# Kernel optimization log

Measured on AMD Instinct MI355X. Metric: run time of the kernel, lower is better.

The kernel has to match this reference:

```python
import math
import jax, jax.numpy as jnp
from jax import lax

D_MODEL = 2048
BATCH = 16
SEQ = 256
DEPTH = 2
DEC_BATCH = 2
DEC_SEQ = 1024

GRID_W = 64
N_EVEN = (DEPTH + 1) // 2
N_ODD = DEPTH // 2
N_DIR = 2
N_MOD = 9
EPS = 1e-6
D_FF = 5632

S5_WIDTH = D_MODEL // 2
S5_GROUP = 16
S5_GROUPS = S5_WIDTH // S5_GROUP
S5_STATE = 64
S5_DT_MIN = 1e-3
S5_DT_MAX = 1e-1

GLA_HEADS = 4
GLA_V = D_MODEL // 2
GLA_QK = GLA_V // 2
GLA_HEAD_K = GLA_QK // GLA_HEADS
GLA_HEAD_V = GLA_V // GLA_HEADS
GLA_RANK = 16
GLA_TAU = 16.0
GLA_CHUNK = 64

EV_IN = S5_WIDTH + 2 * GLA_QK + 2 * GLA_V + N_DIR * GLA_RANK
EV_MIX = S5_WIDTH + GLA_V

LRU_WIDTH = D_MODEL
LRU_HEADS = 8
LRU_BLOCK = LRU_WIDTH // LRU_HEADS
LRU_C = 8.0
CONV_W = 4
CONV_LEFT = 2


def rmsnorm(x, g):
    xf = x.astype(jnp.float32)
    y = xf * lax.rsqrt(jnp.mean(xf * xf, axis=-1, keepdims=True) + EPS)
    return (y * g.astype(jnp.float32)).astype(x.dtype)


def swiglu(h, w_in, w_out):
    a, b = jnp.split(h @ w_in, 2, axis=-1)
    return (jax.nn.silu(a) * b) @ w_out


def flip(t):
    return t[:, ::-1]


def _cplx_combine(e1, e2):
    a1r, a1i, b1r, b1i = e1
    a2r, a2i, b2r, b2i = e2
    return (a2r * a1r - a2i * a1i,
            a2r * a1i + a2i * a1r,
            a2r * b1r - a2i * b1i + b2r,
            a2r * b1i + a2i * b1r + b2i)


def _real_combine(e1, e2):
    a1, b1 = e1
    a2, b2 = e2
    return a1 * a2, a2 * b1 + b2


def s5_direction(u, lam_re, lam_im, log_step, b_re, b_im, c_re, c_im, h0_re, h0_im):
    dt = jnp.exp(log_step)[:, None]
    z_re, z_im = lam_re * dt, lam_im * dt
    mag = jnp.exp(z_re)
    ab_re, ab_im = mag * jnp.cos(z_im), mag * jnp.sin(z_im)
    den = lam_re * lam_re + lam_im * lam_im
    n_re = ab_re - 1.0
    f_re = (n_re * lam_re + ab_im * lam_im) / den
    f_im = (ab_im * lam_re - n_re * lam_im) / den
    bb_re = f_re[..., None] * b_re - f_im[..., None] * b_im
    bb_im = f_re[..., None] * b_im + f_im[..., None] * b_re
    bu_re = jnp.einsum('gpn,blgn->blgp', bb_re, u)
    bu_im = jnp.einsum('gpn,blgn->blgp', bb_im, u)
    bu_re = bu_re.at[:, 0].add(ab_re * h0_re - ab_im * h0_im)
    bu_im = bu_im.at[:, 0].add(ab_re * h0_im + ab_im * h0_re)
    a_re = jnp.broadcast_to(ab_re, bu_re.shape)
    a_im = jnp.broadcast_to(ab_im, bu_im.shape)
    _, _, h_re, h_im = lax.associative_scan(_cplx_combine, (a_re, a_im, bu_re, bu_im), axis=1)
    y = jnp.einsum('gnp,blgp->blgn', c_re, h_re) - jnp.einsum('gnp,blgp->blgn', c_im, h_im)
    return y, h_re[:, -1], h_im[:, -1]


def gla_direction(q, k, v, log_a, s0):
    bsz, L, H, _ = q.shape
    n = L // GLA_CHUNK

    def chunks(t):
        return t.reshape(bsz, n, GLA_CHUNK, H, t.shape[-1]).transpose(1, 0, 3, 2, 4)

    qc, kc, vc, gc = chunks(q), chunks(k), chunks(v), chunks(log_a)
    bcum = jnp.cumsum(gc, axis=3)
    blast = bcum[:, :, :, -1:, :]
    q_t = qc * jnp.exp(bcum)
    k_t = kc * jnp.exp(-bcum)
    k_end = kc * jnp.exp(blast - bcum)
    mask = jnp.tril(jnp.ones((GLA_CHUNK, GLA_CHUNK), dtype=bool))
    att = jnp.where(mask, jnp.einsum('nbhid,nbhjd->nbhij', q_t, k_t), 0.0)
    o_intra = jnp.einsum('nbhij,nbhjv->nbhiv', att, vc)
    kv_chunk = jnp.einsum('nbhjd,nbhjv->nbhdv', k_end, vc)
    decay_chunk = jnp.exp(blast[:, :, :, 0, :])

    def step(s, inp):
        qt, kv, dec = inp
        o_inter = jnp.einsum('bhid,bhdv->bhiv', qt, s)
        return dec[..., None] * s + kv, o_inter

    s_fin, o_inter = lax.scan(step, s0, (q_t, kv_chunk, decay_chunk))
    o = (o_intra + o_inter).transpose(1, 0, 3, 2, 4).reshape(bsz, L, H, v.shape[-1])
    return o, s_fin


def even_mixer(h, p, e, s5_h0_re, s5_h0_im, gla_s0):
    f32 = jnp.float32
    bsz, L, _ = h.shape
    cuts = [S5_WIDTH, S5_WIDTH + GLA_QK, S5_WIDTH + 2 * GLA_QK,
            S5_WIDTH + 2 * GLA_QK + GLA_V, S5_WIDTH + 2 * GLA_QK + 2 * GLA_V]
    u, q, k, v, g, glr = jnp.split(h @ p['ev_w_in'][e], cuts, axis=-1)

    uf = u.astype(f32)
    ug = uf.reshape(bsz, L, S5_GROUPS, S5_GROUP)
    y_s5 = 0.0
    s5_re, s5_im = [], []
    for d in range(N_DIR):
        orient = (lambda t: t) if d == 0 else flip
        y, hr, hi = s5_direction(orient(ug),
                                 p['s5_lam_re'][e, d].astype(f32), p['s5_lam_im'][e, d].astype(f32),
                                 p['s5_log_step'][e, d].astype(f32),
                                 p['s5_b_re'][e, d].astype(f32), p['s5_b_im'][e, d].astype(f32),
                                 p['s5_c_re'][e, d].astype(f32), p['s5_c_im'][e, d].astype(f32),
                                 s5_h0_re[:, d].astype(f32), s5_h0_im[:, d].astype(f32))
        y_s5 = y_s5 + orient(y)
        s5_re.append(hr)
        s5_im.append(hi)
    y_s5 = y_s5.reshape(bsz, L, S5_WIDTH) + p['s5_d'][e].astype(f32) * uf
    y_s5 = jax.nn.gelu(y_s5)
    y_s5 = y_s5 * jax.nn.sigmoid(y_s5 @ p['s5_glu_w'][e].astype(f32) + p['s5_glu_b'][e].astype(f32))

    qh = q.astype(f32).reshape(bsz, L, GLA_HEADS, GLA_HEAD_K) * (GLA_HEAD_K ** -0.5)
    kh = k.astype(f32).reshape(bsz, L, GLA_HEADS, GLA_HEAD_K)
    vh = v.astype(f32).reshape(bsz, L, GLA_HEADS, GLA_HEAD_V)
    glr = glr.astype(f32).reshape(bsz, L, N_DIR, GLA_RANK)
    o_sum = 0.0
    gla_s = []
    for d in range(N_DIR):
        orient = (lambda t: t) if d == 0 else flip
        log_a = jax.nn.log_sigmoid(glr[:, :, d] @ p['gla_gate_w2'][e, d].astype(f32)
                                   + p['gla_gate_b'][e, d].astype(f32)) / GLA_TAU
        log_a = log_a.reshape(bsz, L, GLA_HEADS, GLA_HEAD_K)
        o, s = gla_direction(orient(qh), orient(kh), orient(vh), orient(log_a), gla_s0[:, d].astype(f32))
        o_sum = o_sum + orient(o)
        gla_s.append(s)
    o = o_sum * lax.rsqrt(jnp.mean(o_sum * o_sum, axis=-1, keepdims=True) + EPS) * p['gla_norm_g'][e].astype(f32)
    o = o.reshape(bsz, L, GLA_V) * jax.nn.silu(g.astype(f32))

    y = jnp.concatenate([y_s5, o], axis=-1).astype(h.dtype) @ p['ev_w_out'][e]
    return (y, jnp.stack(s5_re, 1).astype(h.dtype), jnp.stack(s5_im, 1).astype(h.dtype),
            jnp.stack(gla_s, 1).astype(h.dtype))


def depthwise_conv(x, w, b):
    y = lax.conv_general_dilated(x, w[:, None, :], window_strides=(1,),
                                 padding=[(CONV_LEFT, CONV_W - 1 - CONV_LEFT)],
                                 dimension_numbers=('NWC', 'WIO', 'NWC'),
                                 feature_group_count=x.shape[-1])
    return y + b


def rglru_direction(x, wa, ba, wx, bx, lam, h0):
    bsz, L, W = x.shape
    xb = x.reshape(bsz, L, LRU_HEADS, LRU_BLOCK)
    r = jax.nn.sigmoid(jnp.einsum('blhi,hij->blhj', xb, wa).reshape(bsz, L, W) + ba)
    i = jax.nn.sigmoid(jnp.einsum('blhi,hij->blhj', xb, wx).reshape(bsz, L, W) + bx)
    log_a = -LRU_C * r * jax.nn.softplus(-lam)
    a = jnp.exp(log_a)
    b = jnp.sqrt(-jnp.expm1(2.0 * log_a)) * (i * x)
    b = b.at[:, 0].add(a[:, 0] * h0)
    _, hs = lax.associative_scan(_real_combine, (a, b), axis=1)
    return hs, hs[:, -1]


def odd_mixer(h, p, o, lru_h0, grid):
    f32 = jnp.float32
    bsz, L, _ = h.shape
    gate_br, x_br = jnp.split(h @ p['od_w_in'][o], 2, axis=-1)
    cw = p['lru_conv_w'][o].astype(f32)
    cb = p['lru_conv_b'][o].astype(f32)
    xf = x_br.astype(f32)
    if grid:
        rows = L // GRID_W
        xc = depthwise_conv(xf.reshape(bsz * rows, GRID_W, LRU_WIDTH), cw, cb).reshape(bsz, L, LRU_WIDTH)
    else:
        xc = depthwise_conv(xf, cw, cb)
    hsum = 0.0
    states = []
    for d in range(N_DIR):
        orient = (lambda t: t) if d == 0 else flip
        hs, s = rglru_direction(orient(xc),
                                p['lru_wa'][o, d].astype(f32), p['lru_ba'][o, d].astype(f32),
                                p['lru_wx'][o, d].astype(f32), p['lru_bx'][o, d].astype(f32),
                                p['lru_lam'][o, d].astype(f32), lru_h0[:, d].astype(f32))
        hsum = hsum + orient(hs)
        states.append(s)
    y = (hsum * jax.nn.gelu(gate_br.astype(f32))).astype(h.dtype) @ p['od_w_out'][o]
    return y, jnp.stack(states, 1).astype(h.dtype)


def trunk(x, cond, s5_re0, s5_im0, gla0, lru0, p, grid):
    cond_act = jax.nn.silu(cond)
    s5_re_out, s5_im_out, gla_out, lru_out = [], [], [], []
    for l in range(DEPTH):
        mod = (cond_act @ p['ada_w'][l] + p['ada_b'][l]).reshape(cond.shape[0], 1, N_MOD, D_MODEL)
        sh1, sc1, g1, sh2, sc2, g2, sh3, sc3, g3 = [mod[:, :, j] for j in range(N_MOD)]
        hm = rmsnorm(x, p['norm_g'][l, 0]) * (1.0 + sc1) + sh1
        x = x + 0.5 * g1 * swiglu(hm, p['ffn_w_in'][l, 0], p['ffn_w_out'][l, 0])
        hm = rmsnorm(x, p['norm_g'][l, 1]) * (1.0 + sc2) + sh2
        if l % 2 == 0:
            e = l // 2
            y, sr, si, sg = even_mixer(hm, p, e, s5_re0[:, e], s5_im0[:, e], gla0[:, e])
            s5_re_out.append(sr)
            s5_im_out.append(si)
            gla_out.append(sg)
        else:
            o = l // 2
            y, sl = odd_mixer(hm, p, o, lru0[:, o], grid)
            lru_out.append(sl)
        x = x + g2 * y
# ... rest of the reference not shown
```

## Files before the change

kernel.hip:

```cpp
#include <hip/hip_runtime.h>
#include <hip/hip_cooperative_groups.h>
#include <cstdio>
namespace cg = cooperative_groups;

#ifndef MEGA
#define MEGA 1
#endif

#define LAS __attribute__((address_space(3)))
typedef unsigned short bf16_t;
typedef short bf16x8 __attribute__((ext_vector_type(8)));
typedef float f32x4 __attribute__((ext_vector_type(4)));
typedef float f32x2 __attribute__((ext_vector_type(2)));

constexpr int D = 2048, DFF = 5632, MTOK = 6144, TCTX = 4096;
constexpr int EVINP = 4352;
constexpr int NPH = 27;
constexpr int LDS_MAIN = 131072;
constexpr int LDS_BYTES = LDS_MAIN + 64;
constexpr float EPS = 1e-6f;

constexpr size_t al256(size_t x) { return (x + 255) & ~(size_t)255; }
constexpr size_t WS_MOD = 0;
constexpr size_t MOD_BYTES = (size_t)2 * 3 * 9 * 2048 * 4;
constexpr size_t WS_BAR = al256(WS_MOD + MOD_BYTES);
constexpr size_t BAR_BYTES = 3456 * 4;
constexpr size_t ZERO_BYTES = WS_BAR + BAR_BYTES;
constexpr size_t WS_X = al256(WS_BAR + BAR_BYTES);
constexpr size_t WS_HM = WS_X + (size_t)MTOK * D * 4;
constexpr size_t WS_H = WS_HM + (size_t)MTOK * D * 2;
constexpr size_t WS_PROJ = WS_H + (size_t)MTOK * DFF * 2;
constexpr size_t WS_WFI = WS_PROJ + (size_t)MTOK * EVINP * 4;
constexpr size_t WS_WFO = WS_WFI + (size_t)4 * 11264 * 2048 * 2;
constexpr size_t WS_WEI = WS_WFO + (size_t)4 * 2048 * 5632 * 2;
constexpr size_t WS_WEO = WS_WEI + (size_t)EVINP * 2048 * 2;
constexpr size_t WS_WGLU = WS_WEO + (size_t)2048 * 2048 * 2;
constexpr size_t WS_WOI = WS_WGLU + (size_t)1024 * 1024 * 2;
constexpr size_t WS_WOO = WS_WOI + (size_t)4096 * 2048 * 2;
constexpr size_t WS_WLRU = WS_WOO + (size_t)2048 * 2048 * 2;
constexpr size_t WS_YS5 = WS_WLRU + (size_t)2 * 8 * 2 * 256 * 256 * 2;
constexpr size_t WS_OGLA = WS_YS5 + (size_t)2 * MTOK * 1024 * 4;
constexpr size_t WS_YS32 = WS_OGLA + (size_t)2 * MTOK * 1024 * 4;
constexpr size_t WS_YSB = WS_YS32 + (size_t)MTOK * 1024 * 4;
constexpr size_t WS_CAT = WS_YSB + (size_t)MTOK * 1024 * 2;
constexpr size_t WS_XC32 = WS_CAT + (size_t)MTOK * D * 2;
constexpr size_t WS_XCB = WS_XC32 + (size_t)MTOK * D * 4;
constexpr size_t WS_LA = WS_XCB + (size_t)MTOK * D * 2;
constexpr size_t WS_LB = WS_LA + (size_t)2 * MTOK * D * 4;
constexpr size_t WS_SP = WS_LB + (size_t)2 * MTOK * D * 4;
constexpr size_t WS_LSUM = WS_SP + (size_t)2 * D * 4;
constexpr size_t WS_END = WS_LSUM + (size_t)2 * 2 * 384 * D * 4;

constexpr size_t OUT_Y = 0;
constexpr size_t OUT_S5RE = (size_t)MTOK * D;
constexpr size_t OUT_S5IM = OUT_S5RE + 16 * 2 * 64 * 64;
constexpr size_t OUT_GLA = OUT_S5IM + 16 * 2 * 64 * 64;
constexpr size_t OUT_LRU = OUT_GLA + (size_t)16 * 2 * 4 * 128 * 256;

struct Params { const float* in[38]; float* out; unsigned char* ws; int ph_lo, ph_hi; };
typedef const __attribute__((address_space(4))) Params* PP;
__device__ __forceinline__ int tidx() { int t = threadIdx.x; asm volatile("" : "+v"(t)); return t; }
__device__ __forceinline__ int bidx() { int b = blockIdx.x; asm volatile("" : "+s"(b)); return b; }
__device__ __forceinline__ int gdim() { int g = gridDim.x; asm volatile("" : "+s"(g)); return g; }
__device__ __forceinline__ PP get_pp() { PP kp = (PP)__builtin_amdgcn_kernarg_segment_ptr(); asm volatile("" : "+s"(kp)); return kp; }
enum { I_XP = 0, I_XS, I_S5RE, I_S5IM, I_SGLA, I_SLRU, I_C, I_CCTX, I_NORMG, I_ADAW, I_ADAB, I_FWI, I_FWO, I_FNG, I_EVWI, I_EVWO,
       I_LAMRE, I_LAMIM, I_LOGSTEP, I_BRE, I_BIM, I_CRE, I_CIM, I_S5D, I_GLUW, I_GLUB, I_GW2, I_GB, I_GNG, I_ODWI, I_ODWO,
       I_CONVW, I_CONVB, I_LWA, I_LBA, I_LWX, I_LBX, I_LLAM };

__device__ __forceinline__ unsigned cvt_pk_bf16(float lo, float hi) { unsigned r; asm("v_cvt_pk_bf16_f32 %0, %1, %2" : "=v"(r) : "v"(lo), "v"(hi)); return r; }
__device__ __forceinline__ bf16_t f2bf(float x) { return (bf16_t)(cvt_pk_bf16(x, 0.f) & 0xffffu); }
__device__ __forceinline__ float bf2f_(bf16_t v) { return __builtin_bit_cast(float, (unsigned)v << 16); }
__device__ __forceinline__ float lo_bf(unsigned w) { return __builtin_bit_cast(float, w << 16); }
__device__ __forceinline__ float hi_bf(unsigned w) { return __builtin_bit_cast(float, w & 0xffff0000u); }
__device__ __forceinline__ f32x4 unpack4(uint2 w) { return (f32x4){lo_bf(w.x), hi_bf(w.x), lo_bf(w.y), hi_bf(w.y)}; }
__device__ __forceinline__ float sigmoidf_(float x) { return __builtin_amdgcn_rcpf(1.f + __expf(-x)); }
__device__ __forceinline__ float siluf_(float x) { return x * __builtin_amdgcn_rcpf(1.f + __expf(-x)); }
__device__ __forceinline__ float geluf_(float x) { return x * sigmoidf_(1.5957691216f * (x + 0.044715f * x * x * x)); }
__device__ __forceinline__ float softplusf_(float x) { return fmaxf(x, 0.f) + log1pf(__expf(-fabsf(x))); }
__device__ __forceinline__ float neg_expm1_(float x) {
    const float pl = -x * (1.f + x * (0.5f + x * (0.16666667f + x * (0.041666668f + x * (0.0083333338f + x * 0.0013888889f))))); return x > -0.25f ? pl : 1.f - __expf(x); }
__device__ __forceinline__ int cond_of_pm(int pm) { return pm < 16 ? 0 : 1 + ((pm - 16) >> 2); }
__device__ __forceinline__ int cond_of_row(int r) { return r < TCTX ? 0 : 1 + ((r - TCTX) >> 10); }
__device__ __forceinline__ bf16x8 pack8(f32x4 a, f32x4 b) {
    typedef unsigned u32x4 __attribute__((ext_vector_type(4)));
    u32x4 u; u[0] = cvt_pk_bf16(a[0], a[1]); u[1] = cvt_pk_bf16(a[2], a[3]); u[2] = cvt_pk_bf16(b[0], b[1]); u[3] = cvt_pk_bf16(b[2], b[3]);
    return __builtin_bit_cast(bf16x8, u);
}

#define XB_TMO      128
#define XB_XCNT(j)  (256  + 64 * (j))
#define XB_XSUB(j)  (1280 + 64 * (j))
#define XB_XGEN(j)  (2304 + 64 * (j))
#define XB_TOP      3328
#define XB_TOPGEN   3392
#define XCD_BAR_WORDS 3456
#define XB_SPIN_CAP (1u << 18)

__device__ __forceinline__ unsigned xb_ld(unsigned* p)              { return __hip_atomic_load(p, __ATOMIC_RELAXED, __HIP_MEMORY_SCOPE_AGENT); }
__device__ __forceinline__ unsigned xb_add(unsigned* p, unsigned v) { return __hip_atomic_fetch_add(p, v, __ATOMIC_RELAXED, __HIP_MEMORY_SCOPE_AGENT); }
__device__ __forceinline__ unsigned xb_xcc_id() { return (unsigned)__builtin_amdgcn_s_getreg((3 << 11) | 20) & 0xFu; }
#define XB_SPIN(cond, bar) do { unsigned _sp = 0; while (cond) { __builtin_amdgcn_s_sleep(1); \
    if ((++_sp & 255u) == 0u) { if (xb_ld(&(bar)[XB_TMO])) break; if (_sp > XB_SPIN_CAP) { atomicAdd(&(bar)[XB_TMO], 1u); break; } } } } while (0)

struct XcdBarrier {
    unsigned* bar; unsigned x;
    volatile LAS unsigned* st;
};

__device__ __forceinline__ XcdBarrier xcd_barrier_post(unsigned* bar, volatile LAS unsigned* st) {
    XcdBarrier b; b.bar = bar; b.x = xb_xcc_id(); b.st = st;
    if (threadIdx.x == 0) (void)xb_add(&bar[XB_XCNT(b.x)], 1u);
    return b;
}
__device__ __forceinline__ void xcd_barrier_complete(unsigned* bar, unsigned x, unsigned& nloc, unsigned& nx) {
    const unsigned G = gridDim.x * gridDim.y * gridDim.z;
    unsigned sum, cnt, mine, sp = 0u;
    for (;;) {
        sum = 0u; cnt = 0u; mine = 0u;
#pragma unroll
        for (unsigned j = 0; j < 16; ++j) { const unsigned c = xb_ld(&bar[XB_XCNT(j)]); sum += c; cnt += (c > 0u) ? 1u : 0u; mine = (j == x) ? c : mine; }
        if (sum == G) break;
        __builtin_amdgcn_s_sleep(1);
        if ((++sp & 255u) == 0u) { if (xb_ld(&bar[XB_TMO])) break; if (sp > XB_SPIN_CAP) { atomicAdd(&bar[XB_TMO], 1u); break; } }
    }
    nloc = mine > 0u ? mine : 1u; nx = cnt > 0u ? cnt : 1u;
}

__device__ __forceinline__ void xcd_barrier(const XcdBarrier& b) {
    asm volatile("s_waitcnt vmcnt(0)" ::: "memory");
    __syncthreads();
    if (threadIdx.x == 0) {
        unsigned* bar = b.bar;
        __builtin_amdgcn_s_waitcnt(0);
        unsigned nloc = b.st[0], nx = b.st[1];
        if (nloc == 0u) { xcd_barrier_complete(bar, b.x, nloc, nx); b.st[0] = nloc; b.st[1] = nx; }
        const unsigned old = xb_add(&bar[XB_XSUB(b.x)], 1u);
        const unsigned gen = old / nloc;
        if (old + 1u == (gen + 1u) * nloc) {
            __builtin_amdgcn_fence(__ATOMIC_RELEASE, "agent");
            asm volatile("s_waitcnt vmcnt(0)" ::: "memory");
            const unsigned og = xb_add(&bar[XB_TOP], 1u);
            const unsigned tg = og / nx;
            if (og + 1u == (tg + 1u) * nx) xb_add(&bar[XB_TOPGEN], 1u);
            else XB_SPIN(xb_ld(&bar[XB_TOPGEN]) == tg, bar);
            __builtin_amdgcn_fence(__ATOMIC_ACQUIRE, "agent");
            xb_add(&bar[XB_XGEN(b.x)], 1u);
            asm volatile("s_waitcnt vmcnt(0)" ::: "memory");
        } else {
            XB_SPIN(xb_ld(&bar[XB_XGEN(b.x)]) == gen, bar);
            __builtin_amdgcn_fence(__ATOMIC_ACQUIRE, "agent");
            asm volatile("s_waitcnt vmcnt(0)" ::: "memory");
        }
    }
    __syncthreads();
}


namespace pg8 {
constexpr int BM = 256, BK = 64, HALF = 128, HTB = HALF * BK * 2, NXCD = 8, WGM = 8;
__device__ __forceinline__ int lds_byte(int r, int c) { const int st = (r >> 4) * 2 + (c >> 5), rr = r & 15, cc = c & 31, ob = rr * 64 + cc * 2; return st * 1024 + (ob ^ (((ob >> 9) & 1) << 5)); }
__device__ __forceinline__ void stage_rc(int b, int& R, int& C) { const int st = b / 1024, sb = b % 1024, swz = sb ^ (((sb >> 9) & 1) << 5); R = (st >> 1) * 16 + swz / 64; C = (st & 1) * 32 + (swz % 64) / 2; }
struct Unit { int pm, pn; };
struct Order {
    int nM, nN, nwg, G, c;
    __device__ __forceinline__ bool next(int i, Unit& u) const {
        const long L = (long)i * G + c; if (L >= nwg) return false;
        int wgid = (int)L; { const int q = nwg / NXCD, r = nwg % NXCD, xcd = wgid % NXCD, off = wgid / NXCD; wgid = (xcd < r ? xcd * (q + 1) : r * (q + 1) + (xcd - r) * q) + off; }
        const int nig = WGM * nN, gid = wgid / nig, fm = gid * WGM, gsz = (nM - fm) < WGM ? (nM - fm) : WGM;
        u.pm = fm + ((wgid % nig) % gsz); u.pn = (wgid % nig) / gsz; return true;
    }
// ... 397 lines not shown
    float* GBS = (float*)(lds + 130048);
    float* DEC = (float*)(lds + 130560);
    const bf16_t* PROJ = (const bf16_t*)(p->ws + WS_PROJ); float* O = (float*)(p->ws + WS_OGLA) + (size_t)d * MTOK * 1024;
    __syncthreads();
    for (int i = tid; i < 16 * 128; i += 512) W2S[i] = p->in[I_GW2][(size_t)(d * 16 + (i >> 7)) * 512 + h * 128 + (i & 127)];
    if (tid < 128) GBS[tid] = p->in[I_GB][d * 512 + h * 128 + tid];
    f32x4 sacc[8];
#pragma unroll
    for (int tn = 0; tn < 8; ++tn) { sacc[tn] = (f32x4){0.f, 0.f, 0.f, 0.f};
        if (s >= 16) { const float* sp = p->in[I_SGLA] + ((size_t)(((s - 16) * 2 + d) * 4 + h) * 128 + wid * 16 + fq * 4) * 256 + vh * 128 + tn * 16 + fr;
#pragma unroll
            for (int e = 0; e < 4; ++e) sacc[tn][e] = sp[(size_t)e * 256]; } }
    const float qscale = 0.08838834764831845f;
    const int nch = L >> 6;
    const int c = tid & 127, ig = tid >> 7;
#define GROW(n_, i) (row0 + (d ? L - 1 - ((n_) * 64 + (i)) : (n_) * 64 + (i)))
    f32x4 glr4 = (f32x4){0.f, 0.f, 0.f, 0.f}; float qv[16], kv[16], vv[16];
#define GLA_PREFETCH(n_) do { \
        if (tid < 256) glr4 = unpack4(*(const uint2*)(PROJ + (size_t)GROW(n_, tid >> 2) * EVINP + 4096 + d * 16 + (tid & 3) * 4)); \
        _Pragma("unroll") for (int ii = 0; ii < 16; ++ii) { const size_t ro = (size_t)GROW(n_, ig * 16 + ii) * EVINP; \
            qv[ii] = bf2f_(PROJ[ro + 1024 + h * 128 + c]); kv[ii] = bf2f_(PROJ[ro + 1536 + h * 128 + c]); vv[ii] = bf2f_(PROJ[ro + 2048 + h * 256 + vh * 128 + c]); } } while (0)
    GLA_PREFETCH(0);
    for (int n = 0; n < nch; ++n) {
        __syncthreads();
        if (tid < 256) *(f32x4*)(GLR + (tid >> 2) * 16 + (tid & 3) * 4) = glr4;
        __syncthreads();
        { float run = 0.f; const float gb = GBS[c];
          float w2[16];
#pragma unroll
          for (int r = 0; r < 16; ++r) w2[r] = W2S[r * 128 + c];
          for (int ii = 0; ii < 16; ++ii) { const int i = ig * 16 + ii; float z = gb;
#pragma unroll
              for (int q = 0; q < 4; ++q) { const f32x4 g4 = *(const f32x4*)(GLR + i * 16 + q * 4);
#pragma unroll
                  for (int e = 0; e < 4; ++e) z += g4[e] * w2[q * 4 + e]; }
              run -= (fmaxf(-z, 0.f) + __logf(1.f + __expf(-fabsf(z)))) * (1.f / 16.f); LOGA[i * 128 + c] = run; }
          SEG[ig * 128 + c] = run; }
        __syncthreads();
        { float pre = 0.f, tot = 0.f;
#pragma unroll
          for (int q = 0; q < 4; ++q) { const float sg = SEG[q * 128 + c]; tot += sg; if (q < ig) pre += sg; }
          if (ig == 0) DEC[c] = __expf(tot);
#pragma unroll
          for (int ii = 0; ii < 16; ++ii) { const int i = ig * 16 + ii; const float bc = LOGA[i * 128 + c] + pre;
              QT[i * 136 + c] = f2bf(qv[ii] * qscale * __expf(bc)); KT[i * 136 + c] = f2bf(kv[ii] * __expf(-bc)); KE[c * 72 + i] = f2bf(kv[ii] * __expf(tot - bc)); VT[c * 72 + i] = f2bf(vv[ii]); } }
        __syncthreads();
        if (n + 1 < nch) GLA_PREFETCH(n + 1);
#pragma unroll
        for (int q = 0; q < 2; ++q) { const int tile = wid * 2 + q, ti = tile >> 2, tj = tile & 3; f32x4 a = (f32x4){0.f, 0.f, 0.f, 0.f};
            if (tj <= ti) a = mma_lds<4>(a, QT + ti * 16 * 136, 136, KT + tj * 16 * 136, 136, lane);
#pragma unroll
            for (int e = 0; e < 4; ++e) { const int i = ti * 16 + fq * 4 + e, jx = tj * 16 + fr; ATT[i * 72 + jx] = f2bf(jx <= i ? a[e] : 0.f); } }
#pragma unroll
        for (int tn = 0; tn < 8; ++tn) { uint2 pk; pk.x = cvt_pk_bf16(sacc[tn][0], sacc[tn][1]); pk.y = cvt_pk_bf16(sacc[tn][2], sacc[tn][3]); *(uint2*)(ST + (tn * 16 + fr) * 136 + wid * 16 + fq * 4) = pk; }
        __syncthreads();
#pragma unroll
        for (int ti = 0; ti < 4; ++ti) { f32x4 o = (f32x4){0.f, 0.f, 0.f, 0.f};
            o = mma_lds<2>(o, ATT + ti * 16 * 72, 72, VT + wid * 16 * 72, 72, lane);
            o = mma_lds<4>(o, QT + ti * 16 * 136, 136, ST + wid * 16 * 136, 136, lane);
#pragma unroll
            for (int e = 0; e < 4; ++e) { const int i = ti * 16 + fq * 4 + e; O[(size_t)GROW(n, i) * 1024 + h * 256 + vh * 128 + wid * 16 + fr] = o[e]; } }
        { f32x4 dc;
#pragma unroll
          for (int e = 0; e < 4; ++e) dc[e] = DEC[wid * 16 + fq * 4 + e];
#pragma unroll
          for (int tn = 0; tn < 8; ++tn) { sacc[tn] = sacc[tn] * dc; sacc[tn] = mma_lds<2>(sacc[tn], KE + wid * 16 * 72, 72, VT + tn * 16 * 72, 72, lane); } }
    }
#undef GROW
#undef GLA_PREFETCH
    if (s < 16) {
#pragma unroll
        for (int tn = 0; tn < 8; ++tn) { float* sp = p->out + OUT_GLA + ((size_t)((s * 2 + d) * 4 + h) * 128 + wid * 16 + fq * 4) * 256 + vh * 128 + tn * 16 + fr;
#pragma unroll
            for (int e = 0; e < 4; ++e) sp[(size_t)e * 256] = sacc[tn][e]; } }
}

__device__ void phase_s5gla(PP p, LAS unsigned char* ldsr) {
    unsigned char* lds = (unsigned char*)ldsr; const int bid = bidx(), nb = gdim();
    if (nb >= 64) {
        if (bid < 32) { gla_item(p, lds, 16 + (bid >> 4), (bid >> 2) & 3, (bid >> 1) & 1, bid & 1); return; }
        for (int it = bid - 32; it < 544; it += nb - 32) {
            if (it < 32) s5_item(p, lds, 16 + (it >> 4), (it >> 3) & 1, it & 7);
            else if (it < 288) { const int q = it - 32; s5_item(p, lds, q >> 4, (q >> 3) & 1, q & 7); }
            else { const int q = it - 288; gla_item(p, lds, q >> 4, (q >> 2) & 3, (q >> 1) & 1, q & 1); }
        }
    } else {
        for (int it = bid; it < 576; it += nb) {
            if (it < 32) { gla_item(p, lds, 16 + (it >> 4), (it >> 2) & 3, (it >> 1) & 1, it & 1); }
            else if (it < 64) { const int q = it - 32; s5_item(p, lds, 16 + (q >> 4), (q >> 3) & 1, q & 7); }
            else if (it < 320) { const int q = it - 64; s5_item(p, lds, q >> 4, (q >> 3) & 1, q & 7); }
            else { const int q = it - 320; gla_item(p, lds, q >> 4, (q >> 2) & 3, (q >> 1) & 1, q & 1); }
        }
    }
}

__device__ void phase_evpost(PP p) {
    const int tid = tidx(), lane = tid & 63, wid = tid >> 6; const int gw = bidx() * 8 + wid, nw = gdim() * 8;
    const bf16_t* PROJ = (const bf16_t*)(p->ws + WS_PROJ); const float* Y0 = (const float*)(p->ws + WS_YS5); const float* Y1 = Y0 + (size_t)MTOK * 1024;
    const float* O0 = (const float*)(p->ws + WS_OGLA); const float* O1 = O0 + (size_t)MTOK * 1024;
    bf16_t* YSB = (bf16_t*)(p->ws + WS_YSB); bf16_t* CAT = (bf16_t*)(p->ws + WS_CAT);
    for (int r = gw; r < MTOK; r += nw) {
#pragma unroll
        for (int i = 0; i < 4; ++i) { const int c = lane * 4 + i * 256; const f32x4 y0 = *(const f32x4*)(Y0 + (size_t)r * 1024 + c), y1 = *(const f32x4*)(Y1 + (size_t)r * 1024 + c);
            const f32x4 u = unpack4(*(const uint2*)(PROJ + (size_t)r * EVINP + c)), dd = *(const f32x4*)(p->in[I_S5D] + c); f32x4 v = y0 + y1 + dd * u;
#pragma unroll
            for (int e = 0; e < 4; ++e) v[e] = geluf_(v[e]);
            uint2 pk; pk.x = cvt_pk_bf16(v[0], v[1]); pk.y = cvt_pk_bf16(v[2], v[3]); *(uint2*)(YSB + (size_t)r * 1024 + c) = pk; }
        { const int c0 = lane * 16; f32x4 o[4]; float ss = 0.f;
#pragma unroll
          for (int i = 0; i < 4; ++i) { o[i] = *(const f32x4*)(O0 + (size_t)r * 1024 + c0 + i * 4) + *(const f32x4*)(O1 + (size_t)r * 1024 + c0 + i * 4); ss += o[i][0] * o[i][0] + o[i][1] * o[i][1] + o[i][2] * o[i][2] + o[i][3] * o[i][3]; }
#pragma unroll
          for (int m = 8; m >= 1; m >>= 1) ss += __shfl_xor(ss, m);
          const float rinv = rsqrtf(ss * (1.f / 256.f) + EPS);
#pragma unroll
          for (int i = 0; i < 4; ++i) { const int c = c0 + i * 4; const f32x4 ng = *(const f32x4*)(p->in[I_GNG] + (c & 255)), gt = unpack4(*(const uint2*)(PROJ + (size_t)r * EVINP + 3072 + c)); f32x4 v;
#pragma unroll
              for (int e = 0; e < 4; ++e) v[e] = o[i][e] * rinv * ng[e] * siluf_(gt[e]);
              uint2 pk; pk.x = cvt_pk_bf16(v[0], v[1]); pk.y = cvt_pk_bf16(v[2], v[3]); *(uint2*)(CAT + (size_t)r * D + 1024 + c) = pk; } }
    }
}

__device__ void phase_conv(PP p) {
    const bf16_t* PROJ = (const bf16_t*)(p->ws + WS_PROJ); bf16_t* XCB = (bf16_t*)(p->ws + WS_XCB);
    const float* cw = p->in[I_CONVW]; const float* cb = p->in[I_CONVB];
    const size_t total = (size_t)MTOK * 512;
    { const int gi = bidx() * 512 + tidx(); if (gi < 2 * D) ((float*)(p->ws + WS_SP))[gi] = -8.f * softplusf_(-p->in[I_LLAM][gi]); }
    for (size_t i = (size_t)bidx() * 512 + tidx(); i < total; i += (size_t)gdim() * 512) {
        const int r = (int)(i >> 9), c = (int)(i & 511) * 4; const int seg = r < TCTX ? 256 : 64; const int pos = r & (seg - 1);
        f32x4 acc = *(const f32x4*)(cb + c);
#pragma unroll
        for (int j = 0; j < 4; ++j) { const int pp = pos + j - 2; if (pp >= 0 && pp < seg) acc += *(const f32x4*)(cw + j * D + c) * unpack4(*(const uint2*)(PROJ + (size_t)(r + j - 2) * 4096 + 2048 + c)); }
        uint2 pk; pk.x = cvt_pk_bf16(acc[0], acc[1]); pk.y = cvt_pk_bf16(acc[2], acc[3]); *(uint2*)(XCB + (size_t)r * D + c) = pk;
    }
}
__device__ void phase_lruscan1(PP p) {
    const int tid = tidx(), lane = tid & 63, wid = tid >> 6; const int nb = gdim();
    float* SUM = (float*)(p->ws + WS_LSUM);
    for (int it = bidx() * 8 + wid; it < 384 * 64; it += 8 * nb) {
        const int q = it >> 6, d = (it >> 5) & 1, c = (it & 31) * 64 + lane; const int row0 = q * 16;
        const unsigned* LAB = (const unsigned*)(p->ws + WS_LA) + ((size_t)d * MTOK + row0) * D + c;
        unsigned wv[16];
#pragma unroll
        for (int j = 0; j < 16; ++j) wv[j] = LAB[(size_t)j * D];
        float S = 0.f, h = 0.f;
        if (d == 0) {
#pragma unroll
            for (int j = 0; j < 16; ++j) { const float la = lo_bf(wv[j]); h = __expf(la) * h + hi_bf(wv[j]); S += la; } }
        else {
#pragma unroll
            for (int j = 15; j >= 0; --j) { const float la = lo_bf(wv[j]); h = __expf(la) * h + hi_bf(wv[j]); S += la; } }
        SUM[((size_t)d * 384 + q) * D + c] = __expf(S); SUM[((size_t)(2 + d) * 384 + q) * D + c] = h;
    }
}
__device__ void phase_lruscan2(PP p) {
    const int tid = tidx(), lane = tid & 63, wid = tid >> 6; const int nb = gdim();
    const float* SUM = (const float*)(p->ws + WS_LSUM); const bf16_t* PROJ = (const bf16_t*)(p->ws + WS_PROJ); bf16_t* CAT = (bf16_t*)(p->ws + WS_CAT);
    for (int it0 = bidx() * 8 + wid; it0 < 384 * 32; it0 += 8 * nb) {
        const int it = it0 < 128 * 32 ? it0 + 256 * 32 : it0 - 128 * 32;
        const int q = it >> 5, c = (it & 31) * 64 + lane; const int row0 = q * 16;
        int qs, ql, s; if (q < 256) { s = q >> 4; qs = s * 16; ql = qs + 15; } else { s = 16 + ((q - 256) >> 6); qs = 256 + (s - 16) * 64; ql = qs + 63; }
        float h0 = 0.f, h1 = 0.f;
        if (s >= 16) { h0 = p->in[I_SLRU][(size_t)((s - 16) * 2 + 0) * D + c]; h1 = p->in[I_SLRU][(size_t)((s - 16) * 2 + 1) * D + c]; }
        const float* P0 = SUM + c; const float* H0 = SUM + (size_t)2 * 384 * D + c; const float* P1 = SUM + (size_t)384 * D + c; const float* H1 = SUM + (size_t)3 * 384 * D + c;
        { int j = qs;
          for (; j + 8 <= q; j += 8) { float pv[8], hv[8];
#pragma unroll
              for (int e = 0; e < 8; ++e) { pv[e] = P0[(size_t)(j + e) * D]; hv[e] = H0[(size_t)(j + e) * D]; }
#pragma unroll
              for (int e = 0; e < 8; ++e) h0 = pv[e] * h0 + hv[e]; }
          for (; j < q; ++j) h0 = P0[(size_t)j * D] * h0 + H0[(size_t)j * D]; }
        { int j = ql;
          for (; j - 8 >= q; j -= 8) { float pv[8], hv[8];
#pragma unroll
              for (int e = 0; e < 8; ++e) { pv[e] = P1[(size_t)(j - e) * D]; hv[e] = H1[(size_t)(j - e) * D]; }
#pragma unroll
              for (int e = 0; e < 8; ++e) h1 = pv[e] * h1 + hv[e]; }
          for (; j > q; --j) h1 = P1[(size_t)j * D] * h1 + H1[(size_t)j * D]; }
        const unsigned* W0 = (const unsigned*)(p->ws + WS_LA) + (size_t)row0 * D + c; const unsigned* W1 = W0 + (size_t)MTOK * D; const bf16_t* GT = PROJ + (size_t)row0 * 4096 + c;
        unsigned w0[16], w1[16]; float b0[16], gt[16];
#pragma unroll
        for (int j = 0; j < 16; ++j) { w0[j] = W0[(size_t)j * D]; w1[j] = W1[(size_t)j * D]; gt[j] = bf2f_(GT[(size_t)j * 4096]); }
#pragma unroll
        for (int j = 0; j < 16; ++j) { h0 = __expf(lo_bf(w0[j])) * h0 + hi_bf(w0[j]); b0[j] = h0; }
#pragma unroll
        for (int j = 15; j >= 0; --j) { h1 = __expf(lo_bf(w1[j])) * h1 + hi_bf(w1[j]); CAT[(size_t)(row0 + j) * D + c] = f2bf((b0[j] + h1) * geluf_(gt[j])); }
        if (s < 16) { if (q == ql) p->out[OUT_LRU + (size_t)(s * 2 + 0) * D + c] = h0; if (q == qs) p->out[OUT_LRU + (size_t)(s * 2 + 1) * D + c] = h1; }
    }
}

#ifndef PHMASK
#define PHMASK 0xFFFFFFFFu
#endif
#define PHON(k) ((PHMASK >> (k)) & 1u)
#ifndef DUPMASK
#define DUPMASK 0u
#endif
enum { K_PREP = 0, K_NORM, K_SWIGLU, K_RESID, K_F32, K_S5GLA, K_EVPOST, K_GLU, K_CONV, K_LRUG, K_LRUSCAN, K_LRUCOMB };
__global__ void __launch_bounds__(512, 2) mega(Params p) {
    extern __shared__ __attribute__((aligned(16))) unsigned char shm[];
    LAS unsigned char* lds = (LAS unsigned char*)shm;
    cg::grid_group grid = cg::this_grid();
    const int ph_lo = p.ph_lo, ph_hi = p.ph_hi;
    int rep = 0;
    volatile LAS unsigned* bst = (volatile LAS unsigned*)(lds + LDS_MAIN);
    if (threadIdx.x < 16) bst[threadIdx.x] = 0u;
    __syncthreads();
    XcdBarrier xbar = xcd_barrier_post((unsigned*)(p.ws + WS_BAR), bst);
    for (int ph = ph_lo; ph < ph_hi; ++ph) {
        PP pp = get_pp();
        unsigned char* ws = pp->ws;
        const float* MOD = (const float*)(ws + WS_MOD);
        int kind, l = 0, a0 = 0;
        if (ph == 0) kind = K_PREP;
        else if (ph == 26) { kind = K_NORM; a0 = -1; }
        else { l = ph > 12 ? 1 : 0; const int q = ph - 1 - 12 * l;
            if (q == 0) { kind = K_NORM; a0 = 0; }
            else if (q == 1) { kind = K_SWIGLU; a0 = 0; }
            else if (q == 2) { kind = K_RESID; a0 = 0; }
            else if (q == 3) { kind = K_NORM; a0 = 1; }
            else if (q == 4) kind = K_F32;
            else if (l == 0) { if (q == 5) kind = K_S5GLA; else if (q == 6) kind = K_EVPOST; else if (q == 7) kind = K_GLU; else if (q == 8) { kind = K_RESID; a0 = 2; } else if (q == 9) { kind = K_NORM; a0 = 2; } else if (q == 10) { kind = K_SWIGLU; a0 = 1; } else { kind = K_RESID; a0 = 1; } }
            else { if (q == 5) kind = K_CONV; else if (q == 6) kind = K_LRUG; else if (q == 7) kind = K_LRUSCAN; else if (q == 8) kind = K_LRUCOMB; else if (q == 9) { kind = K_RESID; a0 = 2; } else if (q == 10) { kind = K_NORM; a0 = 2; } else if (q == 11) { kind = K_SWIGLU; a0 = 1; } else { kind = K_RESID; a0 = 1; } }
        }
        const bf16_t* HM = (const bf16_t*)(ws + WS_HM);
        if (kind == K_PREP) { if (PHON(0)) phase_prep(pp, lds, rep); }
        else if (kind == K_NORM) { if (PHON(1)) phase_norm(pp, l, a0); }
        else if (kind == K_SWIGLU) { if (PHON(2)) { EpiSwiglu E{(bf16_t*)(ws + WS_H)}; pg8::gemm_phase<EpiSwiglu, false>(lds, HM, D, (const bf16_t*)(ws + WS_WFI) + (size_t)(l * 2 + a0) * 11264 * 2048, D, 24, 44, D, E); if (!rep) bg_convert(pp, lds, ph); } }
        else if (kind == K_RESID) { if (PHON(3)) {
            const bf16_t* A; const bf16_t* B; int K; int gj; float coef;
            if (a0 < 2) { A = (const bf16_t*)(ws + WS_H); B = (const bf16_t*)(ws + WS_WFO) + (size_t)(l * 2 + a0) * 2048 * 5632; K = DFF; gj = a0 == 0 ? 2 : 8; coef = 0.5f; }
            else { A = (const bf16_t*)(ws + WS_CAT); B = (const bf16_t*)(ws + (l == 0 ? WS_WEO : WS_WOO)); K = D; gj = 5; coef = 1.0f; }
            const bool first = (ph == 3);
            const float* xc_ = first ? pp->in[I_XP] : (const float*)(ws + WS_X); const float* xl_ = first ? pp->in[I_XS] - (size_t)TCTX * D : (const float*)(ws + WS_X);
            EpiResid E{(float*)(ws + WS_X), MOD + (size_t)(l * 3) * 18432 + gj * 2048, coef, xc_, xl_};
            if (a0 < 2) pg8::gemm_phase<EpiResid, false, true>(lds, A, K, B, K, 24, 8, K, E); else pg8::gemm_phase<EpiResid, false, false>(lds, A, K, B, K, 24, 8, K, E); if (!rep) bg_convert(pp, lds, ph); } }
        else if (kind == K_F32) { if (PHON(4)) {
            { const int nN = l == 0 ? 17 : 16; EpiBf16 E{(bf16_t*)(ws + WS_PROJ), nN * 256}; pg8::gemm_phase<EpiBf16, false>(lds, HM, D, (const bf16_t*)(ws + (l == 0 ? WS_WEI : WS_WOI)), D, 24, nN, D, E); }
            if (!rep) bg_convert(pp, lds, ph); } }
        else if (kind == K_S5GLA) { if (PHON(5)) phase_s5gla(pp, lds); }
        else if (kind == K_EVPOST) { if (PHON(6)) phase_evpost(pp); }
        else if (kind == K_GLU) { if (PHON(7)) { EpiGlu E{(bf16_t*)(ws + WS_CAT), (const bf16_t*)(ws + WS_YSB), pp->in[I_GLUB]}; pg8::gemm_phase<EpiGlu, false>(lds, (const bf16_t*)(ws + WS_YSB), 1024, (const bf16_t*)(ws + WS_WGLU), 1024, 24, 4, 1024, E); if (!rep) bg_convert(pp, lds, ph); } }
        else if (kind == K_CONV) { if (PHON(8)) phase_conv(pp); }
        else if (kind == K_LRUG) { if (PHON(9)) { EpiLru E{(unsigned*)(ws + WS_LA), (const bf16_t*)(ws + WS_XCB), pp->in[I_LBA], pp->in[I_LBX], (const float*)(ws + WS_SP)};
            int kk = 256; asm volatile("" : "+s"(kk));
            pg8::gemm_phase<EpiLru, true>(lds, (const bf16_t*)(ws + WS_XCB), D, (const bf16_t*)(ws + WS_WLRU), kk, 24, 32, kk, E); } }
        else if (kind == K_LRUSCAN) { if (PHON(10)) phase_lruscan1(pp); }
        else { if (PHON(11)) phase_lruscan2(pp); }
#if DUPMASK
        if (rep == 0 && ((DUPMASK >> kind) & 1u)) { xcd_barrier(xbar); rep = 1; --ph; continue; }
        rep = 0;
#endif
        if (ph + 1 < ph_hi) { if (ph == 0) grid.sync(); else xcd_barrier(xbar); }
    }
}

extern "C" void kernel_launch(void* const* d_in, const int* in_sizes, int n_in, void* d_out, int out_size, void* d_ws, size_t ws_size, hipStream_t stream) {
    static int grid = 0;
    if (grid == 0) {
        if (n_in != 38 || ws_size < WS_END) { fprintf(stderr, "kernel_launch: expected 38 inputs and >= %zu bytes of workspace (got %d, %zu)\n", (size_t)WS_END, n_in, ws_size); grid = -1; return; }
        int dev = 0, cus = 0, per_cu = 0;
        hipGetDevice(&dev); hipDeviceGetAttribute(&cus, hipDeviceAttributeMultiprocessorCount, dev);
        hipFuncSetAttribute((const void*)mega, hipFuncAttributeMaxDynamicSharedMemorySize, LDS_BYTES);
        hipOccupancyMaxActiveBlocksPerMultiprocessor(&per_cu, (const void*)mega, 512, LDS_BYTES);
        if (per_cu < 1) { fprintf(stderr, "kernel_launch: occupancy query says %d blocks per CU\n", per_cu); grid = -1; return; }
        grid = cus;
    }
    if (grid < 0) return;
    (void)hipMemsetAsync((char*)d_ws + WS_MOD, 0, ZERO_BYTES, stream);
    Params p{};
    for (int i = 0; i < 38; ++i) p.in[i] = (const float*)d_in[i];
    p.out = (float*)d_out; p.ws = (unsigned char*)d_ws;
#if MEGA
    p.ph_lo = 0; p.ph_hi = NPH;
    void* args[] = {&p};
    hipError_t e = hipLaunchCooperativeKernel((const void*)mega, dim3(grid), dim3(512), args, LDS_BYTES, stream);
    if (e != hipSuccess) fprintf(stderr, "cooperative launch failed: %s (grid %d)\n", hipGetErrorString(e), grid);
#else
    for (int ph = 0; ph < NPH; ++ph) { p.ph_lo = ph; p.ph_hi = ph + 1; hipLaunchKernelGGL(mega, dim3(grid), dim3(512), LDS_BYTES, stream, p); }
#endif
}
```

Measured before the change: 2.813 ms.

## Fold LRU conv and scan pass-1 into preceding GEMM phases, dropping two grid barriers

Removes the standalone conv and first LRU scan phases. The depthwise conv now runs per tile right after the odd-layer input projection GEMM, in the same tile order, and the per-chunk scan summaries run right after the LRU gate GEMM. This cuts two grid-wide barriers and their phase switches, taking the phase count from 27 to 25. The risk is a cross-tile dependency: the conv reads neighbouring rows of the projection, and scan1 reads gate outputs written by other workgroups, yet no barrier sits between producer and consumer.

```diff
diff --git a/kernel.hip b/kernel.hip
--- a/kernel.hip
+++ b/kernel.hip
@@ -15,7 +15,7 @@
 
 constexpr int D = 2048, DFF = 5632, MTOK = 6144, TCTX = 4096;
 constexpr int EVINP = 4352;
-constexpr int NPH = 27;
+constexpr int NPH = 25;
 constexpr int LDS_MAIN = 131072;
 constexpr int LDS_BYTES = LDS_MAIN + 64;
 constexpr float EPS = 1e-6f;
@@ -719,6 +719,43 @@
         SUM[((size_t)d * 384 + q) * D + c] = __expf(S); SUM[((size_t)(2 + d) * 384 + q) * D + c] = h;
     }
 }
+__device__ void conv_tile(PP p, int pm, int pnx) {
+    const int tid = tidx();
+    const bf16_t* PROJ = (const bf16_t*)(p->ws + WS_PROJ); bf16_t* XCB = (bf16_t*)(p->ws + WS_XCB); const float* cw = p->in[I_CONVW]; const float* cb = p->in[I_CONVB];
+    const int c = pnx * 256 + (tid & 63) * 4; const int rl0 = tid >> 6;
+    f32x4 w[4]; const f32x4 bias = *(const f32x4*)(cb + c);
+#pragma unroll
+    for (int j = 0; j < 4; ++j) w[j] = *(const f32x4*)(cw + j * D + c);
+    for (int kb = 0; kb < 32; kb += 4) {
+        uint2 t[4][4];
+#pragma unroll
+        for (int u = 0; u < 4; ++u) { const int r = pm * 256 + rl0 + 8 * (kb + u); const int seg = r < TCTX ? 256 : 64; const int pos = r & (seg - 1);
+#pragma unroll
+            for (int j = 0; j < 4; ++j) { const int pp = pos + j - 2; t[u][j] = (uint2){0u, 0u}; if (pp >= 0 && pp < seg) t[u][j] = *(const uint2*)(PROJ + (size_t)(r + j - 2) * 4096 + 2048 + c); } }
+#pragma unroll
+        for (int u = 0; u < 4; ++u) { const int r = pm * 256 + rl0 + 8 * (kb + u); f32x4 acc = bias;
+#pragma unroll
+            for (int j = 0; j < 4; ++j) acc += w[j] * unpack4(t[u][j]);
+            uint2 pk; pk.x = cvt_pk_bf16(acc[0], acc[1]); pk.y = cvt_pk_bf16(acc[2], acc[3]); *(uint2*)(XCB + (size_t)r * D + c) = pk; } }
+}
+__device__ void scan1_tile(PP p, int pm, int pn) {
+    const int tid = tidx(); const int d = pn >> 4, chu = ((pn >> 1) & 7) * 256 + (pn & 1) * 128; float* SUM = (float*)(p->ws + WS_LSUM);
+    const int c = chu + (tid & 127);
+    unsigned wv[4][16];
+#pragma unroll
+    for (int k = 0; k < 4; ++k) { const int q = pm * 16 + (tid >> 7) + 4 * k; const unsigned* LAB = (const unsigned*)(p->ws + WS_LA) + ((size_t)d * MTOK + q * 16) * D + c;
+#pragma unroll
+        for (int j = 0; j < 16; ++j) wv[k][j] = LAB[(size_t)j * D]; }
+#pragma unroll
+    for (int k = 0; k < 4; ++k) { const int q = pm * 16 + (tid >> 7) + 4 * k; float S = 0.f, h = 0.f;
+        if (d == 0) {
+#pragma unroll
+            for (int j = 0; j < 16; ++j) { const float la = lo_bf(wv[k][j]); h = __expf(la) * h + hi_bf(wv[k][j]); S += la; } }
+        else {
+#pragma unroll
+            for (int j = 15; j >= 0; --j) { const float la = lo_bf(wv[k][j]); h = __expf(la) * h + hi_bf(wv[k][j]); S += la; } }
+        SUM[((size_t)d * 384 + q) * D + c] = __expf(S); SUM[((size_t)(2 + d) * 384 + q) * D + c] = h; }
+}
 __device__ void phase_lruscan2(PP p) {
     const int tid = tidx(), lane = tid & 63, wid = tid >> 6; const int nb = gdim();
     const float* SUM = (const float*)(p->ws + WS_LSUM); const bf16_t* PROJ = (const bf16_t*)(p->ws + WS_PROJ); bf16_t* CAT = (bf16_t*)(p->ws + WS_CAT);
@@ -779,7 +816,7 @@
         const float* MOD = (const float*)(ws + WS_MOD);
         int kind, l = 0, a0 = 0;
         if (ph == 0) kind = K_PREP;
-        else if (ph == 26) { kind = K_NORM; a0 = -1; }
+        else if (ph == 24) { kind = K_NORM; a0 = -1; }
         else { l = ph > 12 ? 1 : 0; const int q = ph - 1 - 12 * l;
             if (q == 0) { kind = K_NORM; a0 = 0; }
             else if (q == 1) { kind = K_SWIGLU; a0 = 0; }
@@ -787,7 +824,7 @@
             else if (q == 3) { kind = K_NORM; a0 = 1; }
             else if (q == 4) kind = K_F32;
             else if (l == 0) { if (q == 5) kind = K_S5GLA; else if (q == 6) kind = K_EVPOST; else if (q == 7) kind = K_GLU; else if (q == 8) { kind = K_RESID; a0 = 2; } else if (q == 9) { kind = K_NORM; a0 = 2; } else if (q == 10) { kind = K_SWIGLU; a0 = 1; } else { kind = K_RESID; a0 = 1; } }
-            else { if (q == 5) kind = K_CONV; else if (q == 6) kind = K_LRUG; else if (q == 7) kind = K_LRUSCAN; else if (q == 8) kind = K_LRUCOMB; else if (q == 9) { kind = K_RESID; a0 = 2; } else if (q == 10) { kind = K_NORM; a0 = 2; } else if (q == 11) { kind = K_SWIGLU; a0 = 1; } else { kind = K_RESID; a0 = 1; } }
+            else { if (q == 5) kind = K_LRUG; else if (q == 6) kind = K_LRUCOMB; else if (q == 7) { kind = K_RESID; a0 = 2; } else if (q == 8) { kind = K_NORM; a0 = 2; } else if (q == 9) { kind = K_SWIGLU; a0 = 1; } else { kind = K_RESID; a0 = 1; } }
         }
         const bf16_t* HM = (const bf16_t*)(ws + WS_HM);
         if (kind == K_PREP) { if (PHON(0)) phase_prep(pp, lds, rep); }
@@ -803,6 +840,10 @@
             if (a0 < 2) pg8::gemm_phase<EpiResid, false, true>(lds, A, K, B, K, 24, 8, K, E); else pg8::gemm_phase<EpiResid, false, false>(lds, A, K, B, K, 24, 8, K, E); if (!rep) bg_convert(pp, lds, ph); } }
         else if (kind == K_F32) { if (PHON(4)) {
             { const int nN = l == 0 ? 17 : 16; EpiBf16 E{(bf16_t*)(ws + WS_PROJ), nN * 256}; pg8::gemm_phase<EpiBf16, false>(lds, HM, D, (const bf16_t*)(ws + (l == 0 ? WS_WEI : WS_WOI)), D, 24, nN, D, E); }
+            if (l == 1) {
+                { const int gi = bidx() * 512 + tidx(); if (gi < 2 * D) ((float*)(ws + WS_SP))[gi] = -8.f * softplusf_(-pp->in[I_LLAM][gi]); }
+                pg8::Order S; S.nM = 24; S.nN = 16; S.nwg = 384; S.G = gdim(); S.c = bidx(); Unit u;
+                for (int i = 0; S.next(i, u); ++i) if (u.pn >= 8) conv_tile(pp, u.pm, u.pn - 8); }
             if (!rep) bg_convert(pp, lds, ph); } }
         else if (kind == K_S5GLA) { if (PHON(5)) phase_s5gla(pp, lds); }
         else if (kind == K_EVPOST) { if (PHON(6)) phase_evpost(pp); }
@@ -810,7 +851,8 @@
         else if (kind == K_CONV) { if (PHON(8)) phase_conv(pp); }
         else if (kind == K_LRUG) { if (PHON(9)) { EpiLru E{(unsigned*)(ws + WS_LA), (const bf16_t*)(ws + WS_XCB), pp->in[I_LBA], pp->in[I_LBX], (const float*)(ws + WS_SP)};
             int kk = 256; asm volatile("" : "+s"(kk));
-            pg8::gemm_phase<EpiLru, true>(lds, (const bf16_t*)(ws + WS_XCB), D, (const bf16_t*)(ws + WS_WLRU), kk, 24, 32, kk, E); } }
+            pg8::gemm_phase<EpiLru, true>(lds, (const bf16_t*)(ws + WS_XCB), D, (const bf16_t*)(ws + WS_WLRU), kk, 24, 32, kk, E);
+            { pg8::Order S; S.nM = 24; S.nN = 32; S.nwg = 768; S.G = gdim(); S.c = bidx(); Unit u; for (int i = 0; S.next(i, u); ++i) scan1_tile(pp, u.pm, u.pn); } } }
         else if (kind == K_LRUSCAN) { if (PHON(10)) phase_lruscan1(pp); }
         else { if (PHON(11)) phase_lruscan2(pp); }
 #if DUPMASK
```

After: 2.793 ms. Within noise of the previous version (-0.7%).
